# Kernel optimization log

Hardware: AMD Instinct MI355X
Metric: run time of the kernel (lower is better)

## Reference

```python
import jax, jax.numpy as jnp
from jax import lax

D_MODEL = 2048
BATCH = 4
SEQ = 2048
DEPTH = 1
DEC_BATCH = 128
DEC_SEQ = 1

BR_W = D_MODEL // 2
N_BRANCH = 3
GMLP_GROUPS = 4
CHUNK = 128
LRU_BLOCKS = 8
LRU_BLOCK = BR_W // LRU_BLOCKS
CONV_W = 4
LRU_C = 8.0
N_MEM = 256
XA_HEADS = 4
XA_HEAD_DIM = BR_W // XA_HEADS
D_FF = 5632
IN_COLS = 5 * BR_W + N_BRANCH * D_MODEL
LN_EPS = 1e-5
ALPHA = (2.0 * DEPTH) ** 0.25
BETA = (8.0 * DEPTH) ** -0.25


def layer_norm(x, g, b):
    xf = x.astype(jnp.float32)
    mu = jnp.mean(xf, axis=-1, keepdims=True)
    var = jnp.mean(jnp.square(xf - mu), axis=-1, keepdims=True)
    return ((xf - mu) * lax.rsqrt(var + LN_EPS) * g.astype(jnp.float32) + b.astype(jnp.float32)).astype(x.dtype)


def swiglu_ffn(x, w_gu, w_down):
    g, u = jnp.split(x @ w_gu, 2, axis=-1)
    return (jax.nn.silu(g) * u) @ w_down


def chunk_spatial_gate(u, v, w_s, b_s):
    bsz, t, c = v.shape
    cl = min(t, CHUNK)
    pad = (-t) % cl
    vp = jnp.pad(v, ((0, 0), (0, pad), (0, 0)))
    nc = (t + pad) // cl
    vc = vp.reshape(bsz, nc, cl, GMLP_GROUPS, c // GMLP_GROUPS)
    mask = jnp.tril(jnp.ones((cl, cl), dtype=bool))
    w = jnp.where(mask, w_s[:, :cl, :cl], jnp.zeros((), w_s.dtype))
    s = jnp.einsum('gts,bnsgc->bntgc', w, vc) + b_s[:, :cl].T[None, None, :, :, None]
    s = s.reshape(bsz, nc * cl, c)[:, :t]
    return u * s


def causal_conv(x, buf, w, b):
    t = x.shape[1]
    xp = jnp.concatenate([buf.astype(x.dtype), x], axis=1)
    out = b
    for k in range(CONV_W):
        out = out + xp[:, k:k + t] * w[k]
    return out, xp[:, -(CONV_W - 1):]


def rg_lru(x, h0, w_a, b_a, w_x, b_x, lam):
    bsz, t, c = x.shape
    xb = x.reshape(bsz, t, LRU_BLOCKS, LRU_BLOCK)
    r = jax.nn.sigmoid((jnp.einsum('btki,kij->btkj', xb, w_a).reshape(bsz, t, c) + b_a).astype(jnp.float32))
    i = jax.nn.sigmoid((jnp.einsum('btki,kij->btkj', xb, w_x).reshape(bsz, t, c) + b_x).astype(jnp.float32))
    log_a = -LRU_C * r * jax.nn.softplus(-lam.astype(jnp.float32))
    a = jnp.exp(log_a)
    bterm = jnp.sqrt(-jnp.expm1(2.0 * log_a)) * (i * x.astype(jnp.float32))
    bterm = bterm.at[:, 0].add(a[:, 0] * h0.astype(jnp.float32))

    def combine(p, q):
        a1, b1 = p
        a2, b2 = q
        return a1 * a2, a2 * b1 + b2

    _, h = lax.associative_scan(combine, (a, bterm), axis=1)
    return h.astype(x.dtype), h[:, -1].astype(x.dtype)


def cross_attention(q, k, v):
    s = jnp.einsum('bthd,bmhd->bhtm', q, k).astype(jnp.float32) * (XA_HEAD_DIM ** -0.5)
    p = jax.nn.softmax(s, axis=-1).astype(v.dtype)
    return jnp.einsum('bhtm,bmhd->bthd', p, v)


def memory_kv(mem, g, b, w_kv):
    bsz = mem.shape[0]
    k, v = jnp.split(layer_norm(mem, g, b) @ w_kv, 2, axis=-1)
    return (k.reshape(bsz, N_MEM, XA_HEADS, XA_HEAD_DIM), v.reshape(bsz, N_MEM, XA_HEADS, XA_HEAD_DIM))


def token_mixer(x, mem_k, mem_v, conv_buf, h0, p):
    bsz, t, _ = x.shape
    z = x @ p['w_in']
    u, v, rx, rg, q, gl = jnp.split(z, [BR_W, 2 * BR_W, 3 * BR_W, 4 * BR_W, 5 * BR_W], axis=-1)
    u = jax.nn.gelu(u)
    v = layer_norm(jax.nn.gelu(v), p['gmlp_ln_g'], p['gmlp_ln_b'])
    y_gmlp = chunk_spatial_gate(u, v, p['gmlp_w_s'], p['gmlp_b_s'])
    xc, new_buf = causal_conv(rx, conv_buf, p['conv_w'], p['conv_b'])
    h, h_last = rg_lru(xc, h0, p['lru_w_a'], p['lru_b_a'], p['lru_w_x'], p['lru_b_x'], p['lru_lambda'])
    y_lru = jax.nn.gelu(rg) * h
    y_xa = cross_attention(q.reshape(bsz, t, XA_HEADS, XA_HEAD_DIM), mem_k, mem_v).reshape(bsz, t, BR_W)
    ys = jnp.stack([y_gmlp, y_lru, y_xa], axis=2)
    proj = jnp.einsum('btkc,kcd->btkd', ys, p['w_branch'])
    gates = jax.nn.sigmoid(gl.reshape(bsz, t, N_BRANCH, D_MODEL) + p['gate_b'])
    merged = jnp.einsum('btkd,btkd->btd', gates, proj)
    return merged @ p['w_out'], v, new_buf, h_last


def decoder_layer(x, mem_k, mem_v, conv_buf, h0, p):
    x = layer_norm(ALPHA * x + 0.5 * swiglu_ffn(x, p['ffn1_w_gu'], p['ffn1_w_down']), p['ln1_g'], p['ln1_b'])
    m, v_rows, new_buf, h_last = token_mixer(x, mem_k, mem_v, conv_buf, h0, p)
    x = layer_norm(ALPHA * x + m, p['ln2_g'], p['ln2_b'])
    x = layer_norm(ALPHA * x + 0.5 * swiglu_ffn(x, p['ffn2_w_gu'], p['ffn2_w_down']), p['ln3_g'], p['ln3_b'])
    return x, v_rows, new_buf, h_last


def _nrm(key, shape, scale):
    return scale * jax.random.normal(key, shape, jnp.float32)


def _gain(key, shape):
    return 1.0 + _nrm(key, shape, 0.02)


def setup_inputs(seed: int = 0) -> dict:
    key = jax.random.key(seed)
    ks = list(jax.random.split(key, 48))
    L, D = DEPTH, D_MODEL
    x_prompt = _nrm(ks[0], (BATCH, SEQ, D), 1.0)
    x_sample = _nrm(ks[1], (DEC_BATCH, DEC_SEQ, D), 1.0)
    mem_prompt = _nrm(ks[2], (BATCH, N_MEM, D), 1.0)
    cache_mem_k = _nrm(ks[3], (L, DEC_BATCH, N_MEM, XA_HEADS, XA_HEAD_DIM), 1.0)
    cache_mem_v = _nrm(ks[4], (L, DEC_BATCH, N_MEM, XA_HEADS, XA_HEAD_DIM), BETA)
    state_conv = _nrm(ks[5], (L, DEC_BATCH, CONV_W - 1, BR_W), 1.0)
    state_lru_h = _nrm(ks[6], (L, DEC_BATCH, BR_W), 0.5)
    ffn1_w_gu = _nrm(ks[7], (L, D, 2 * D_FF), BETA * D ** -0.5)
    ffn1_w_down = _nrm(ks[8], (L, D_FF, D), BETA * D_FF ** -0.5)
    ln1_g = _gain(ks[9], (L, D))
    ln1_b = _nrm(ks[10], (L, D), 0.02)
    w_in = _nrm(ks[11], (L, D, IN_COLS), D ** -0.5)
    gate_b = _nrm(ks[12], (L, N_BRANCH, D), 0.1)
    gmlp_ln_g = _gain(ks[13], (L, BR_W))
    gmlp_ln_b = _nrm(ks[14], (L, BR_W), 0.02)
    gmlp_w_s = _nrm(ks[15], (L, GMLP_GROUPS, CHUNK, CHUNK), CHUNK ** -0.5)
    gmlp_b_s = 1.0 + _nrm(ks[16], (L, GMLP_GROUPS, CHUNK), 0.1)
    conv_w = _nrm(ks[17], (L, CONV_W, BR_W), CONV_W ** -0.5)
    conv_b = _nrm(ks[18], (L, BR_W), 0.02)
    lru_w_a = _nrm(ks[19], (L, LRU_BLOCKS, LRU_BLOCK, LRU_BLOCK), LRU_BLOCK ** -0.5)
    lru_b_a = _nrm(ks[20], (L, BR_W), 0.02)
    lru_w_x = _nrm(ks[21], (L, LRU_BLOCKS, LRU_BLOCK, LRU_BLOCK), LRU_BLOCK ** -0.5)
    lru_b_x = _nrm(ks[22], (L, BR_W), 0.02)
    a_c = jax.random.uniform(ks[23], (L, BR_W), jnp.float32, 0.9, 0.999)
    a_base = a_c ** (1.0 / LRU_C)
    lru_lambda = jnp.log(a_base) - jnp.log1p(-a_base)
    mem_ln_g = _gain(ks[24], (L, D))
    mem_ln_b = _nrm(ks[25], (L, D), 0.02)
    w_mem_kv = jnp.concatenate([_nrm(ks[26], (L, D, BR_W), D ** -0.5),
                                _nrm(ks[27], (L, D, BR_W), BETA * D ** -0.5)], axis=-1)
    w_branch = _nrm(ks[28], (L, N_BRANCH, BR_W, D), BETA * BR_W ** -0.5)
    w_out = _nrm(ks[29], (L, D, D), BETA * D ** -0.5)
    ln2_g = _gain(ks[30], (L, D))
    ln2_b = _nrm(ks[31], (L, D), 0.02)
    ffn2_w_gu = _nrm(ks[32], (L, D, 2 * D_FF), BETA * D ** -0.5)
    ffn2_w_down = _nrm(ks[33], (L, D_FF, D), BETA * D_FF ** -0.5)
    ln3_g = _gain(ks[34], (L, D))
    ln3_b = _nrm(ks[35], (L, D), 0.02)
    return {'x_prompt': x_prompt, 'x_sample': x_sample, 'mem_prompt': mem_prompt,
            'cache_mem_k': cache_mem_k, 'cache_mem_v': cache_mem_v,
            'state_conv': state_conv, 'state_lru_h': state_lru_h,
            'ffn1_w_gu': ffn1_w_gu, 'ffn1_w_down': ffn1_w_down, 'ln1_g': ln1_g, 'ln1_b': ln1_b,
            'w_in': w_in, 'gate_b': gate_b, 'gmlp_ln_g': gmlp_ln_g, 'gmlp_ln_b': gmlp_ln_b,
            'gmlp_w_s': gmlp_w_s, 'gmlp_b_s': gmlp_b_s, 'conv_w': conv_w, 'conv_b': conv_b,
            'lru_w_a': lru_w_a, 'lru_b_a': lru_b_a, 'lru_w_x': lru_w_x, 'lru_b_x': lru_b_x,
            'lru_lambda': lru_lambda, 'mem_ln_g': mem_ln_g, 'mem_ln_b': mem_ln_b, 'w_mem_kv': w_mem_kv,
            'w_branch': w_branch, 'w_out': w_out, 'ln2_g': ln2_g, 'ln2_b': ln2_b,
            'ffn2_w_gu': ffn2_w_gu, 'ffn2_w_down': ffn2_w_down, 'ln3_g': ln3_g, 'ln3_b': ln3_b}


def reference(x_prompt, x_sample, mem_prompt, cache_mem_k, cache_mem_v, state_conv, state_lru_h,
              ffn1_w_gu, ffn1_w_down, ln1_g, ln1_b, w_in, gate_b, gmlp_ln_g, gmlp_ln_b, gmlp_w_s, gmlp_b_s,
              conv_w, conv_b, lru_w_a, lru_b_a, lru_w_x, lru_b_x, lru_lambda, mem_ln_g, mem_ln_b, w_mem_kv,
              w_branch, w_out, ln2_g, ln2_b, ffn2_w_gu, ffn2_w_down, ln3_g, ln3_b):
    xp, xs = x_prompt, x_sample
    bsz_p = x_prompt.shape[0]
    mk_p, mv_p, cb_p, hh_p, cb_s, hh_s, vr_s = [], [], [], [], [], [], []
    for l in range(DEPTH):
        p = {'ffn1_w_gu': ffn1_w_gu[l], 'ffn1_w_down': ffn1_w_down[l], 'ln1_g': ln1_g[l], 'ln1_b': ln1_b[l],
             'w_in': w_in[l], 'gate_b': gate_b[l], 'gmlp_ln_g': gmlp_ln_g[l], 'gmlp_ln_b': gmlp_ln_b[l],
             'gmlp_w_s': gmlp_w_s[l], 'gmlp_b_s': gmlp_b_s[l], 'conv_w': conv_w[l], 'conv_b': conv_b[l],
             'lru_w_a': lru_w_a[l], 'lru_b_a': lru_b_a[l], 'lru_w_x': lru_w_x[l], 'lru_b_x': lru_b_x[l],
             'lru_lambda': lru_lambda[l], 'w_branch': w_branch[l], 'w_out': w_out[l],
             'ln2_g': ln2_g[l], 'ln2_b': ln2_b[l], 'ffn2_w_gu': ffn2_w_gu[l], 'ffn2_w_down': ffn2_w_down[l],
             'ln3_g': ln3_g[l], 'ln3_b': ln3_b[l]}
        k_p, v_p = memory_kv(mem_prompt, mem_ln_g[l], mem_ln_b[l], w_mem_kv[l])
        zbuf = jnp.zeros((bsz_p, CONV_W - 1, BR_W), xp.dtype)
        zh = jnp.zeros((bsz_p, BR_W), xp.dtype)
        xp, _, nb_p, nh_p = decoder_layer(xp, k_p, v_p, zbuf, zh, p)
        xs, vrows_s, nb_s, nh_s = decoder_layer(xs, cache_mem_k[l], cache_mem_v[l], state_conv[l], state_lru_h[l], p)
        mk_p.append(k_p)
        mv_p.append(v_p)
        cb_p.append(nb_p)
        hh_p.append(nh_p)
        cb_s.append(nb_s)
        hh_s.append(nh_s)
        vr_s.append(vrows_s)
    return (xp, xs, jnp.stack(mk_p), jnp.stack(mv_p), jnp.stack(cb_p), jnp.stack(hh_p),
            jnp.stack(cb_s), jnp.stack(hh_s), jnp.stack(vr_s))
```

## Files before the change

### kernel.hip

```cpp
#include <hip/hip_runtime.h>
#include <hip/hip_cooperative_groups.h>
#include <cstdio>
#include <cstdint>
namespace cg = cooperative_groups;

#define LAS __attribute__((address_space(3)))
typedef unsigned short bf16_t;
typedef short bf16x8 __attribute__((ext_vector_type(8)));
typedef short bf16x4 __attribute__((ext_vector_type(4)));
typedef float f32x4 __attribute__((ext_vector_type(4)));
typedef float f32x2 __attribute__((ext_vector_type(2)));
typedef unsigned u32x4 __attribute__((ext_vector_type(4)));
typedef unsigned u32x2 __attribute__((ext_vector_type(2)));

constexpr int D = 2048, FF = 5632, BW = 1024, NZ = 11264;
constexpr int MP = 8192, MS = 128, MR = MP + MS, MPAD = 8448;
constexpr int SEQ = 2048, NB = 4, NMEM = 256, NH = 4, HD = 256;
constexpr float LN_EPS = 1e-5f;
constexpr float ALPHA = 1.189207115002721f;
constexpr int NTHREADS = 512, NWAVES = 8;

constexpr int XCD_BAR_WORDS_ = 3456;
constexpr size_t al256(size_t x) { return (x + 255) & ~(size_t)255; }
constexpr size_t WS_WGU1 = 0;
// ... 296 lines not shown
                for (int m = 0; m < 4; ++m) {
                    const size_t off = (size_t)(row0 + ai * HALF + m * 16) * 1024 + c0;
#pragma unroll
                    for (int bj = 0; bj < 2; ++bj) {
                        const f32x4 v0 = acc[ai][bj][m][0], v1 = acc[ai][bj][m][1];
                        *(f32x4*)(ob + off + bj * HALF) = v0; *(f32x4*)(ob + off + bj * HALF + 4) = v1;
                        if (isk) { u32x4 w; w.x = cvt_pk_bf16(v0[0], v0[1]); w.y = cvt_pk_bf16(v0[2], v0[3]); w.z = cvt_pk_bf16(v1[0], v1[1]); w.w = cvt_pk_bf16(v1[2], v1[3]); *(u32x4*)(KB + off + bj * HALF) = w; }
                    }
                }
        } else {
#pragma unroll
            for (int ai = 0; ai < 2; ++ai)
#pragma unroll
                for (int m = 0; m < 4; ++m) {
                    bf16_t* rowp = VT + (size_t)(row0 + ai * HALF + m * 16) * 1024 + col0;
#pragma unroll
                    for (int bj = 0; bj < 2; ++bj) {
                        const f32x4 v0 = acc[ai][bj][m][0], v1 = acc[ai][bj][m][1];
                        u32x4 w; w.x = cvt_pk_bf16(v0[0], v0[1]); w.y = cvt_pk_bf16(v0[2], v0[3]); w.z = cvt_pk_bf16(v1[0], v1[1]); w.w = cvt_pk_bf16(v1[2], v1[3]);
                        *(u32x4*)(rowp + bj * HALF) = w;
                    }
                }
        }
    }
};
struct EpiMerge {
    static constexpr bool PERM = false;
    const bf16_t* Z; float* MG; bf16_t* MB;
    template <int KI> __device__ __forceinline__ void body(const f32x4 (&acc)[2][2][4][2], const Unit& u, int wr, int wc, int fr, int fq) const {
        const int row0 = u.pm * BM + wr * 64 + fr, col0 = u.pn * BM + wc * 32 + 4 * fq;
#pragma unroll
        for (int ai = 0; ai < 2; ++ai)
#pragma unroll
            for (int m2 = 0; m2 < 2; ++m2) {
                u32x2 gw[2][2][2]; f32x4 mg[2][2][2];
#pragma unroll
                for (int mm = 0; mm < 2; ++mm)
#pragma unroll
                    for (int bj = 0; bj < 2; ++bj)
#pragma unroll
                        for (int n = 0; n < 2; ++n) {
                            const int r = row0 + ai * HALF + (2 * m2 + mm) * 16;
                            gw[mm][bj][n] = *(const u32x2*)(Z + (size_t)r * NZ + 5120 + KI * 2048 + col0 + bj * HALF + n * 16);
                            if (KI > 0) mg[mm][bj][n] = *(const f32x4*)(MG + (size_t)r * D + col0 + bj * HALF + n * 16);
                        }
#pragma unroll
                for (int mm = 0; mm < 2; ++mm)
#pragma unroll
                    for (int bj = 0; bj < 2; ++bj)
#pragma unroll
                        for (int n = 0; n < 2; ++n) {
                            const int r = row0 + ai * HALF + (2 * m2 + mm) * 16;
                            const size_t off = (size_t)r * D + col0 + bj * HALF + n * 16;
                            const u32x2 g2 = gw[mm][bj][n];
                            f32x4 v = (f32x4){bflo(g2.x), bfhi(g2.x), bflo(g2.y), bfhi(g2.y)} * acc[ai][bj][2 * m2 + mm][n];
                            if (KI > 0) v += mg[mm][bj][n];
                            if (KI < 2) *(f32x4*)(MG + off) = v;
                            else { u32x2 w; w.x = cvt_pk_bf16(v[0], v[1]); w.y = cvt_pk_bf16(v[2], v[3]); *(u32x2*)(MB + off) = w; }
                        }
            }
    }
    __device__ __forceinline__ void operator()(const f32x4 (&acc)[2][2][4][2], const Unit& u, int wr, int wc, int fr, int fq) const {
        if (u.kind == 0) body<0>(acc, u, wr, wc, fr, fq); else if (u.kind == 1) body<1>(acc, u, wr, wc, fr, fq); else body<2>(acc, u, wr, wc, fr, fq);
    }
};
}

#ifndef PHMASK
#define PHMASK 0xFFFFFFFFu
#endif
#ifndef GREP
#define GREP 1
#endif
#ifndef NREP
#define NREP 1
#endif
#define PHON(n) (((PHMASK) >> (n)) & 1u)
#define LDS_WAIT() asm volatile("s_waitcnt lgkmcnt(0)" ::: "memory")

__device__ __forceinline__ void transpose_item(const float* W, int N, bf16_t* WT, int ldk, int k0, int n0, int dst_row0, LAS float* scr, int lane) {
    f32x4 v[8];
    const int n4 = (lane & 7) * 4, kr = lane >> 3;
#pragma unroll
    for (int i = 0; i < 8; ++i) v[i] = *(const f32x4*)(W + (size_t)(k0 + kr + 8 * i) * N + n0 + n4);
#pragma unroll
    for (int i = 0; i < 8; ++i) { LAS float* d = scr + (kr + 8 * i) * 33 + n4; d[0] = v[i][0]; d[1] = v[i][1]; d[2] = v[i][2]; d[3] = v[i][3]; }
    LDS_WAIT(); asm volatile("" ::: "memory");
    const int c = lane & 7;
#pragma unroll
    for (int j = 0; j < 4; ++j) { const int n = (lane >> 3) + 8 * j; const LAS float* s = scr + (8 * c) * 33 + n;
        u32x4 o; o.x = cvt_pk_bf16(s[0 * 33], s[1 * 33]); o.y = cvt_pk_bf16(s[2 * 33], s[3 * 33]); o.z = cvt_pk_bf16(s[4 * 33], s[5 * 33]); o.w = cvt_pk_bf16(s[6 * 33], s[7 * 33]);
        *(u32x4*)(WT + (size_t)(dst_row0 + n) * ldk + k0 + 8 * c) = o; }
    LDS_WAIT(); asm volatile("" ::: "memory");
}
__device__ __forceinline__ void ln_row(const float* yrow, const float* g, const float* b, float* of, bf16_t* ob, int lane) {
    f32x4 v[8]; float s = 0.f;
#pragma unroll
    for (int j = 0; j < 8; ++j) { v[j] = *(const f32x4*)(yrow + 4 * lane + 256 * j); s += (v[j][0] + v[j][1]) + (v[j][2] + v[j][3]); }
    const float mean = wave_sum(s) * (1.f / D); float s2 = 0.f;
#pragma unroll
    for (int j = 0; j < 8; ++j) { v[j] = v[j] - mean; s2 += (v[j][0] * v[j][0] + v[j][1] * v[j][1]) + (v[j][2] * v[j][2] + v[j][3] * v[j][3]); }
    const float rstd = 1.0f / sqrtf(wave_sum(s2) * (1.f / D) + LN_EPS);
#pragma unroll
    for (int j = 0; j < 8; ++j) {
        const f32x4 gg = *(const f32x4*)(g + 4 * lane + 256 * j), bb = *(const f32x4*)(b + 4 * lane + 256 * j);
        const f32x4 o = v[j] * rstd * gg + bb;
        if (of) *(f32x4*)(of + 4 * lane + 256 * j) = o;
        if (ob) { u32x2 w; w.x = cvt_pk_bf16(o[0], o[1]); w.y = cvt_pk_bf16(o[2], o[3]); *(u32x2*)(ob + 4 * lane + 256 * j) = w; }
    }
}

#define XB_TMO      128
#define XB_XCNT(j)  (256  + 64 * (j))
#define XB_XSUB(j)  (1280 + 64 * (j))
#define XB_XGEN(j)  (2304 + 64 * (j))
#define XB_TOP      3328
#define XB_TOPGEN   3392
#define XCD_BAR_WORDS 3456
#define XB_SPIN_CAP (1u << 22)
__device__ __forceinline__ unsigned xb_ld(unsigned* p)              { return __hip_atomic_load(p, __ATOMIC_RELAXED, __HIP_MEMORY_SCOPE_AGENT); }
__device__ __forceinline__ unsigned xb_add(unsigned* p, unsigned v) { return __hip_atomic_fetch_add(p, v, __ATOMIC_RELAXED, __HIP_MEMORY_SCOPE_AGENT); }
__device__ __forceinline__ unsigned xb_xcc_id() { return (unsigned)__builtin_amdgcn_s_getreg((3 << 11) | 20) & 0xFu; }
#define XB_SPIN(cond, bar) do { unsigned _sp = 0; while (cond) { __builtin_amdgcn_s_sleep(1); \
    if ((++_sp & 255u) == 0u) { if (xb_ld(&(bar)[XB_TMO])) break; if (_sp > XB_SPIN_CAP) { atomicAdd(&(bar)[XB_TMO], 1u); break; } } } } while (0)
struct XcdBarrier { unsigned* bar; unsigned x; volatile LAS unsigned* st; };
__device__ __forceinline__ XcdBarrier xcd_barrier_post(unsigned* bar, volatile LAS unsigned* st) {
    XcdBarrier b; b.bar = bar; b.x = xb_xcc_id(); b.st = st;
    if (threadIdx.x == 0) st[2] = xb_add(&bar[XB_XCNT(b.x)], 1u);
    return b;
}
__device__ __forceinline__ void xcd_barrier_complete(unsigned* bar, unsigned x, unsigned& nloc, unsigned& nx, unsigned& uniform8) {
    const unsigned G = gridDim.x * gridDim.y * gridDim.z;
    unsigned sum, cnt, mine, sp = 0u;
    for (;;) {
        sum = 0u; cnt = 0u; mine = 0u; uniform8 = 1u;
#pragma unroll
        for (unsigned j = 0; j < 16; ++j) { const unsigned c = xb_ld(&bar[XB_XCNT(j)]); sum += c; cnt += (c > 0u) ? 1u : 0u; mine = (j == x) ? c : mine; if (c != ((j < 8u) ? (G >> 3) : 0u)) uniform8 = 0u; }
        if (sum == G) break;
        __builtin_amdgcn_s_sleep(1);
        if ((++sp & 255u) == 0u) { if (xb_ld(&bar[XB_TMO])) break; if (sp > XB_SPIN_CAP) { atomicAdd(&bar[XB_TMO], 1u); break; } }
    }
    nloc = mine > 0u ? mine : 1u; nx = cnt > 0u ? cnt : 1u;
}
__device__ __forceinline__ void xcd_barrier(const XcdBarrier& b) {
    asm volatile("s_waitcnt vmcnt(0)" ::: "memory");
    __syncthreads();
    if (threadIdx.x == 0) {
        unsigned* bar = b.bar;
        __builtin_amdgcn_s_waitcnt(0);
        const unsigned G_ = gridDim.x; unsigned nloc = b.st[0], nx = b.st[1];
        if (nloc == 0u) { unsigned u8; xcd_barrier_complete(bar, b.x, nloc, nx, u8); b.st[0] = nloc; b.st[1] = nx; b.st[3] = ((G_ & 7u) == 0u) ? u8 : 0u; }
        const unsigned old = xb_add(&bar[XB_XSUB(b.x)], 1u);
        const unsigned gen = old / nloc;
        if (old + 1u == (gen + 1u) * nloc) {
            __builtin_amdgcn_fence(__ATOMIC_RELEASE, "agent");
            asm volatile("s_waitcnt vmcnt(0)" ::: "memory");
            const unsigned og = xb_add(&bar[XB_TOP], 1u);
            const unsigned tg = og / nx;
            if (og + 1u == (tg + 1u) * nx) xb_add(&bar[XB_TOPGEN], 1u);
            else XB_SPIN(xb_ld(&bar[XB_TOPGEN]) == tg, bar);
            __builtin_amdgcn_fence(__ATOMIC_ACQUIRE, "agent");
            xb_add(&bar[XB_XGEN(b.x)], 1u);
            asm volatile("s_waitcnt vmcnt(0)" ::: "memory");
        } else {
            XB_SPIN(xb_ld(&bar[XB_XGEN(b.x)]) == gen, bar);
            __builtin_amdgcn_fence(__ATOMIC_ACQUIRE, "agent");
            asm volatile("s_waitcnt vmcnt(0)" ::: "memory");
        }
    }
    __syncthreads();
}

template <int MODE>
__device__ __forceinline__ void skinny(LAS unsigned char* lds, int bid, int G, int wave, int lane, const bf16_t* A, int lda, const bf16_t* Bt, int ldb, int K,
                                       float* Ys, const float* res, float alpha, float scale, const bf16_t* Zs, bf16_t* MBs) {
    const int fr = lane & 15, fq = lane >> 4, tw = wave & 3, kh = wave >> 2;
    LAS f32x4* red = (LAS f32x4*)lds;
    for (int T0 = bid * 4; T0 < 1024; T0 += G * 4) {
        const int T = T0 + tw, rt = T >> 7, ct = T & 127;
        f32x4 tot = (f32x4){0.f, 0.f, 0.f, 0.f};
        if (MODE == 0) {
            const int kb = kh * (K / 2);
            const bf16_t* ap = A + (size_t)(rt * 16 + fr) * lda + kb + fq * 8;
            const bf16_t* bp = Bt + (size_t)(ct * 16 + fr) * ldb + kb + fq * 8;
#pragma unroll 16
            for (int ks = 0; ks < K / 64; ++ks) {
                const bf16x8 af = *(const bf16x8*)(ap + ks * 32), bfv = *(const bf16x8*)(bp + ks * 32);
                tot = __builtin_amdgcn_mfma_f32_16x16x32_bf16(bfv, af, tot, 0, 0, 0);
            }
        } else {
#pragma unroll
            for (int k = 0; k < 3; ++k) {
                const int kb = kh * (BW / 2);
                const bf16_t* ap = A + (size_t)(rt * 16 + fr) * lda + k * BW + kb + fq * 8;
                const bf16_t* bp = Bt + (size_t)k * D * BW + (size_t)(ct * 16 + fr) * ldb + kb + fq * 8;
                f32x4 acc = (f32x4){0.f, 0.f, 0.f, 0.f};
#pragma unroll 8
                for (int ks = 0; ks < BW / 64; ++ks) {
                    const bf16x8 af = *(const bf16x8*)(ap + ks * 32), bfv = *(const bf16x8*)(bp + ks * 32);
                    acc = __builtin_amdgcn_mfma_f32_16x16x32_bf16(bfv, af, acc, 0, 0, 0);
                }
                const u32x2 gw = *(const u32x2*)(Zs + (size_t)(rt * 16 + fr) * NZ + 5120 + k * 2048 + ct * 16 + 4 * fq);
                tot += acc * (f32x4){bflo(gw.x), bfhi(gw.x), bflo(gw.y), bfhi(gw.y)};
            }
        }
        if (kh == 1) red[tw * 64 + lane] = tot;
        __syncthreads();
        if (kh == 0) {
            tot += red[tw * 64 + lane];
            const size_t off = (size_t)(rt * 16 + fr) * D + ct * 16 + 4 * fq;
            if (MODE == 0) { const f32x4 xv = *(const f32x4*)(res + off); *(f32x4*)(Ys + off) = xv * alpha + tot * scale; }
            else { u32x2 w; w.x = cvt_pk_bf16(tot[0], tot[1]); w.y = cvt_pk_bf16(tot[2], tot[3]); *(u32x2*)(MBs + off) = w; }
        }
        __syncthreads();
    }
}

#define WGU1 ((bf16_t*)(P.ws + WS_WGU1))
#define WD1 ((bf16_t*)(P.ws + WS_WD1))
#define WIN ((bf16_t*)(P.ws + WS_WIN))
#define WKV ((bf16_t*)(P.ws + WS_WKV))
#define WBR ((bf16_t*)(P.ws + WS_WBR))
#define WOUT ((bf16_t*)(P.ws + WS_WOUT))
#define WGU2 ((bf16_t*)(P.ws + WS_WGU2))
#define WD2 ((bf16_t*)(P.ws + WS_WD2))
#define WLRU ((bf16_t*)(P.ws + WS_WLRU))
#define WSP ((bf16_t*)(P.ws + WS_WSP))
#define XB ((bf16_t*)(P.ws + WS_XB))
#define Z ((bf16_t*)(P.ws + WS_ZH))
#define H ((bf16_t*)(P.ws + WS_ZH))
#define Y ((float*)(P.ws + WS_Y))
#define X1 ((float*)(P.ws + WS_X1))
#define VP ((bf16_t*)(P.ws + WS_VP))
#define HL ((float*)(P.ws + WS_HL))
// ... 3 lines not shown
#define MEMLN ((bf16_t*)(P.ws + WS_MEMLN))
#define KB ((bf16_t*)(P.ws + WS_KB))
#define VT ((bf16_t*)(P.ws + WS_VT))
__device__ __forceinline__ void p5d_sample_attn(const Params& P, LAS unsigned char* lds, int bid, int G, int tid_in) {
    int tid = tid_in; asm volatile("" : "+v"(tid));
    const int lane = tid & 63, wave = __builtin_amdgcn_readfirstlane(tid >> 6);

        LAS float* sS = (LAS float*)(lds + 131072);
        LAS float* sO = (LAS float*)(lds + 131072 + 1024);
        const int vb = (G % 8 == 0) ? (bid & 7) * (G >> 3) + (bid >> 3) : bid;
        for (int it = vb; it < 512; it += G) {
            const int b = it >> 2, h = it & 3;
            const u32x2 qw = *(const u32x2*)(Z + (size_t)(MP + b) * NZ + 4096 + h * HD + 4 * lane);
            const f32x4 q = (f32x4){bflo(qw.x), bfhi(qw.x), bflo(qw.y), bfhi(qw.y)};
            const float* kbase = P.in[I_CK] + ((size_t)(b * NMEM + 32 * wave) * NH + h) * HD + 4 * lane;
            const float* vbase = P.in[I_CV] + ((size_t)(b * NMEM + 32 * wave) * NH + h) * HD + 4 * lane;
            float d[32];
#pragma unroll
            for (int mi = 0; mi < 32; ++mi) {
                const f32x4 kv = __builtin_nontemporal_load((const f32x4*)(kbase + (size_t)mi * (NH * HD)));
                d[mi] = (kv[0] * q[0] + kv[1] * q[1]) + (kv[2] * q[2] + kv[3] * q[3]);
                if (mi == 15) asm volatile("" ::: "memory");
            }
#pragma unroll
            for (int i = 0; i < 16; ++i) { const bool hi = (lane & 32) != 0; const float snd = hi ? d[i] : d[i + 16], kp = hi ? d[i + 16] : d[i]; d[i] = kp + __shfl_xor(snd, 32); }
#pragma unroll
            for (int i = 0; i < 8; ++i) { const bool hi = (lane & 16) != 0; const float snd = hi ? d[i] : d[i + 8], kp = hi ? d[i + 8] : d[i]; d[i] = kp + __shfl_xor(snd, 16); }
#pragma unroll
            for (int i = 0; i < 4; ++i) { const bool hi = (lane & 8) != 0; const float snd = hi ? d[i] : d[i + 4], kp = hi ? d[i + 4] : d[i]; d[i] = kp + __shfl_xor(snd, 8); }
#pragma unroll
            for (int i = 0; i < 2; ++i) { const bool hi = (lane & 4) != 0; const float snd = hi ? d[i] : d[i + 2], kp = hi ? d[i + 2] : d[i]; d[i] = kp + __shfl_xor(snd, 4); }
            { const bool hi = (lane & 2) != 0; const float snd = hi ? d[0] : d[1], kp = hi ? d[1] : d[0]; d[0] = kp + __shfl_xor(snd, 2); }
            d[0] += __shfl_xor(d[0], 1);
            if ((lane & 1) == 0) sS[32 * wave + (lane >> 1)] = d[0] * 0.0625f;
            f32x4 vv[16];
#pragma unroll
            for (int mi = 0; mi < 16; ++mi) vv[mi] = __builtin_nontemporal_load((const f32x4*)(vbase + (size_t)mi * (NH * HD)));
            __syncthreads();
            float mx = fmaxf(fmaxf(sS[lane], sS[lane + 64]), fmaxf(sS[lane + 128], sS[lane + 192]));
            mx = wave_max(mx);
            float sm = __expf(sS[lane] - mx) + __expf(sS[lane + 64] - mx) + __expf(sS[lane + 128] - mx) + __expf(sS[lane + 192] - mx);
            sm = wave_sum(sm);
            const float inv = 1.0f / sm;
            f32x4 o = (f32x4){0.f, 0.f, 0.f, 0.f};
            f32x4 vw[16];
#pragma unroll
            for (int mi = 0; mi < 16; ++mi) vw[mi] = __builtin_nontemporal_load((const f32x4*)(vbase + (size_t)(16 + mi) * (NH * HD)));
#pragma unroll
            for (int mi = 0; mi < 16; ++mi) { const float p = __expf(sS[32 * wave + mi] - mx) * inv; o += vv[mi] * p; }
#pragma unroll
            for (int mi = 0; mi < 16; ++mi) { const float p = __expf(sS[32 * wave + 16 + mi] - mx) * inv; o += vw[mi] * p; }
            *(LAS f32x4*)(sO + wave * 256 + 4 * lane) = o;
            __syncthreads();
            if (tid < 256) {
                float a = 0.f;
#pragma unroll
                for (int w = 0; w < 8; ++w) a += sO[w * 256 + tid];
                YS[(size_t)(MP + b) * 3072 + 2048 + h * HD + tid] = (bf16_t)(cvt_pk_bf16(a, 0.f) & 0xffffu);
            }
            __syncthreads();
        }
}

__global__ void __launch_bounds__(NTHREADS, 2) fwd_kernel(Params P) {
    extern __shared__ __attribute__((aligned(16))) unsigned char lds_raw[];
    LAS unsigned char* lds = (LAS unsigned char*)lds_raw;
    cg::grid_group grid = cg::this_grid();
    const int tid = threadIdx.x, lane = tid & 63, wave = __builtin_amdgcn_readfirstlane(tid >> 6);
    const int G = gridDim.x, bid = blockIdx.x;
    const int gw = bid * NWAVES + wave, NGW = G * NWAVES;
    float* out = P.out;
    volatile LAS unsigned* bst = (volatile LAS unsigned*)(lds + LDS_BYTES - 64);
    if (tid == 0) { bst[0] = 0u; bst[1] = 0u; }
    __syncthreads();
    const XcdBarrier gbar = xcd_barrier_post((unsigned*)(P.ws + WS_BAR), bst);
#define GRID_BAR() xcd_barrier(gbar)

    if (PHON(0)) {
        LAS float* scr = (LAS float*)(lds + wave * 16384);
        constexpr int IT_GU = (D / 64) * (NZ / 32), IT_DN = (FF / 64) * (D / 32), IT_SQ = (D / 64) * (D / 32), IT_BR = (BW / 64) * (D / 32), IT_LR = 2 * 4;
        constexpr int IT_TOTAL = 3 * IT_GU + 2 * IT_DN + 2 * IT_SQ + 3 * IT_BR + 16 * IT_LR;
        for (int it = gw; it < IT_TOTAL; it += NGW) {
            int r = it; const float* W; bf16_t* WT; int N, ldk, mode = 0;
            if (r < IT_GU) { W = P.in[I_GU1]; WT = WGU1; N = NZ; ldk = D; mode = 1; }
            else if ((r -= IT_GU) < IT_DN) { W = P.in[I_DN1]; WT = WD1; N = D; ldk = FF; }
            else if ((r -= IT_DN) < IT_GU) { W = P.in[I_WIN]; WT = WIN; N = NZ; ldk = D; }
            else if ((r -= IT_GU) < IT_SQ) { W = P.in[I_WKV]; WT = WKV; N = D; ldk = D; }
            else if ((r -= IT_SQ) < 3 * IT_BR) { const int k = r / IT_BR; r -= k * IT_BR; W = P.in[I_WBR] + (size_t)k * BW * D; WT = WBR + (size_t)k * D * BW; N = D; ldk = BW; }
            else if ((r -= 3 * IT_BR) < IT_SQ) { W = P.in[I_WOUT]; WT = WOUT; N = D; ldk = D; }
            else if ((r -= IT_SQ) < IT_GU) { W = P.in[I_GU2]; WT = WGU2; N = NZ; ldk = D; mode = 1; }
            else if ((r -= IT_GU) < IT_DN) { W = P.in[I_DN2]; WT = WD2; N = D; ldk = FF; }
            else { r -= IT_DN; const int m = r / IT_LR; r -= m * IT_LR; const int k = m >> 1, x = m & 1;
                W = (x ? P.in[I_LWX] : P.in[I_LWA]) + (size_t)k * 128 * 128; WT = WLRU + (size_t)k * 256 * 128 + x * 128 * 128; N = 128; ldk = 128; }
            const int nblk = N / 32, kb = r / nblk, nb = r % nblk, n0 = 32 * nb;
            int dr = n0;
            if (mode == 1) dr = (n0 < FF) ? (n0 / 128) * 256 + (n0 % 128) : ((n0 - FF) / 128) * 256 + 128 + ((n0 - FF) % 128);
            transpose_item(W, N, WT, ldk, 64 * kb, n0, dr, scr, lane);
        }
        for (int i = gw * 64 + lane; i < 4 * 128 * 128; i += NGW * 64) { const int t = (i >> 7) & 127, s = i & 127; const float w = P.in[I_WS][i]; WSP[i] = (bf16_t)(cvt_pk_bf16(s <= t ? w : 0.f, 0.f) & 0xffffu); }
        for (size_t i = (size_t)gw * 64 + lane; i < (size_t)MPAD * D / 8; i += (size_t)NGW * 64) {
            const size_t e = i * 8; const int r = (int)(e / D);
            u32x4 w = (u32x4){0u, 0u, 0u, 0u};
            if (r < MR) { const float* src = (r < MP) ? P.in[I_XP] + e : P.in[I_XS] + (e - (size_t)MP * D);
                const f32x4 a = *(const f32x4*)src, b = *(const f32x4*)(src + 4);
                w.x = cvt_pk_bf16(a[0], a[1]); w.y = cvt_pk_bf16(a[2], a[3]); w.z = cvt_pk_bf16(b[0], b[1]); w.w = cvt_pk_bf16(b[2], b[3]); }
            *(u32x4*)(XB + e) = w;
        }
        for (int r = gw; r < 1024; r += NGW) ln_row(P.in[I_MEM] + (size_t)r * D, P.in[I_MLNG], P.in[I_MLNB], nullptr, MEMLN + (size_t)r * D, lane);
    }
    if (P.ws == nullptr) grid.sync();
    GRID_BAR();
    const int vc = bst[3] ? (int)(bst[2] * 8u + gbar.x) : bid;

    if (PHON(1)) {
        pg8::PlainSched S{XB, WGU1, 33, 44, D, D, G, vc};
        pg8::EpiSwiglu E{H, FF};
        pg8::gemm_phase<pg8::PlainSched, pg8::EpiSwiglu, true, true>(lds, D, D, D, S, E);
    }
    GRID_BAR();
    if (PHON(2)) {
        skinny<0>(lds, bid, G, wave, lane, H + (size_t)MP * FF, FF, WD1, FF, FF, Y + (size_t)MP * D, P.in[I_XS], ALPHA, 0.5f, nullptr, nullptr);
        pg8::PlainSched S{H, WD1, 32, 8, FF, FF, G, vc};
        pg8::EpiResid E{Y, P.in[I_XP], ALPHA, 0.5f};
        pg8::gemm_phase<pg8::PlainSched, pg8::EpiResid, true, true>(lds, FF, FF, FF, S, E);
    }
    GRID_BAR();
    if (PHON(3)) for (int r = gw; r < MR; r += NGW) ln_row(Y + (size_t)r * D, P.in[I_LN1G], P.in[I_LN1B], X1 + (size_t)r * D, XB + (size_t)r * D, lane);
    GRID_BAR();

    if (PHON(4)) {
        LAS float* gbl = (LAS float*)(lds + 131072);
        for (int i = tid; i < 3 * D / 4; i += NTHREADS) *(LAS f32x4*)(gbl + 4 * i) = *(const f32x4*)(P.in[I_GATEB] + 4 * i);
        __syncthreads();
        pg8::WinSched S{XB, WIN, MEMLN, WKV, G, vc};
        pg8::EpiWin E{Z, gbl, out + O_MK, out + O_MV, KB, VT};
        pg8::gemm_phase<pg8::WinSched, pg8::EpiWin, true, true>(lds, D, D, D, S, E);
    }
    GRID_BAR();

    const bool dfirst_ = ((bid >> 5) & 1) != 0;
    if (dfirst_ && PHON(8)) p5d_sample_attn(P, lds, bid, G, tid);
    if (PHON(5)) for (int r = gw; r < MR; r += NGW) {
        const bf16_t* zr = Z + (size_t)r * NZ + 1024;
        float v[16]; float s = 0.f;
#pragma unroll
        for (int h = 0; h < 2; ++h) { const u32x4 w = *(const u32x4*)(zr + 8 * lane + 512 * h);
            v[8 * h + 0] = bflo(w.x); v[8 * h + 1] = bfhi(w.x); v[8 * h + 2] = bflo(w.y); v[8 * h + 3] = bfhi(w.y); v[8 * h + 4] = bflo(w.z); v[8 * h + 5] = bfhi(w.z); v[8 * h + 6] = bflo(w.w); v[8 * h + 7] = bfhi(w.w); }
#pragma unroll
        for (int j = 0; j < 16; ++j) s += v[j];
        const float mean = wave_sum(s) * (1.f / BW); float s2 = 0.f;
#pragma unroll
        for (int j = 0; j < 16; ++j) { v[j] -= mean; s2 += v[j] * v[j]; }
        const float rstd = 1.0f / sqrtf(wave_sum(s2) * (1.f / BW) + LN_EPS);
#pragma unroll
        for (int h = 0; h < 2; ++h) {
            const int c0 = 8 * lane + 512 * h; float o[8];
#pragma unroll
            for (int j = 0; j < 8; ++j) o[j] = v[8 * h + j] * rstd * P.in[I_GLNG][c0 + j] + P.in[I_GLNB][c0 + j];
            u32x4 w; w.x = cvt_pk_bf16(o[0], o[1]); w.y = cvt_pk_bf16(o[2], o[3]); w.z = cvt_pk_bf16(o[4], o[5]); w.w = cvt_pk_bf16(o[6], o[7]);
            *(u32x4*)(VP + (size_t)r * BW + c0) = w;
            if (r >= MP) { float* ov = out + O_VS + (size_t)(r - MP) * BW + c0; *(f32x4*)ov = (f32x4){o[0], o[1], o[2], o[3]}; *(f32x4*)(ov + 4) = (f32x4){o[4], o[5], o[6], o[7]}; }
        }
    }
    if (PHON(6)) {
        LAS bf16_t* XCB = (LAS bf16_t*)lds;
        LAS float* AARR = (LAS float*)lds;
        LAS float* XCF = (LAS float*)(lds + 65536);
        for (int it = bid; it < 65 * 8; it += G) {
            const int c = it >> 3, k = it & 7; const bool smp = (c == 64);
            const int r0 = c * 128, ch0 = k * 128;
            int lane_o = lane; asm volatile("" : "+v"(lane_o));
            const int fr = lane_o & 15, fq = lane_o >> 4, rh = wave >> 2, cq = wave & 3;
            bf16x8 wfr[4][4];
            {
                const bf16_t* wb = WLRU + (size_t)k * 256 * 128;
#pragma unroll
                for (int ct = 0; ct < 4; ++ct)
#pragma unroll
                    for (int ks = 0; ks < 4; ++ks) wfr[ct][ks] = *(const bf16x8*)(wb + (size_t)((ct >> 1) * 128 + 32 * cq + 16 * (ct & 1) + fr) * 128 + ks * 32 + fq * 8);
            }
            LAS float* prm = (LAS float*)(lds + 131072 + 4096);
            if (tid < 128) { prm[tid] = P.in[I_LBA][ch0 + tid]; prm[128 + tid] = P.in[I_LBX][ch0 + tid]; prm[256 + tid] = __logf(1.0f + __expf(-P.in[I_LAM][ch0 + tid])); }
            {
                const int c4 = (tid & 31) * 4, rg = tid >> 5;
                const int ch = ch0 + c4;
                const f32x4 w0 = *(const f32x4*)(P.in[I_CONVW] + 0 * BW + ch), w1 = *(const f32x4*)(P.in[I_CONVW] + 1 * BW + ch), w2 = *(const f32x4*)(P.in[I_CONVW] + 2 * BW + ch), w3 = *(const f32x4*)(P.in[I_CONVW] + 3 * BW + ch);
                const f32x4 cb = *(const f32x4*)(P.in[I_CONVB] + ch);
                if (!smp) {
                    const bool first = ((c & 15) == 0);
                    const int rs = rg * 8;
                    const bool hist = !(first && rs == 0);
                    u32x2 zr[11];
#pragma unroll
                    for (int i = 0; i < 11; ++i) { zr[i] = (u32x2){0u, 0u}; if (i >= 3 || hist) zr[i] = *(const u32x2*)(Z + (size_t)(r0 + rs - 3 + i) * NZ + 2048 + ch); }
#define ZF(i) ((f32x4){bflo(zr[i].x), bfhi(zr[i].x), bflo(zr[i].y), bfhi(zr[i].y)})
#pragma unroll
                    for (int i = 0; i < 8; ++i) {
                        const int row = rs + i;
                        const f32x4 x0 = ZF(i + 3);
                        const f32x4 xc = cb + w3 * x0 + w2 * ZF(i + 2) + w1 * ZF(i + 1) + w0 * ZF(i);
                        *(LAS f32x4*)(XCF + row * 128 + c4) = xc;
                        u32x2 w; w.x = cvt_pk_bf16(xc[0], xc[1]); w.y = cvt_pk_bf16(xc[2], xc[3]);
                        *(LAS u32x2*)(XCB + row * 136 + c4) = w;
                        if ((c & 15) == 15 && row >= 125) *(f32x4*)(out + O_CP + (size_t)((c >> 4) * 3 + (row - 125)) * BW + ch) = x0;
                    }
#undef ZF
                } else {
#pragma unroll 4
                    for (int i = 0; i < 8; ++i) {
                        const int row = rg * 8 + i;
                        const float* sc = P.in[I_SCONV] + (size_t)row * 3 * BW + ch;
                        const f32x4 b0 = *(const f32x4*)sc, b1 = *(const f32x4*)(sc + BW), b2 = *(const f32x4*)(sc + 2 * BW);
                        const u32x2 a = *(const u32x2*)(Z + (size_t)(MP + row) * NZ + 2048 + ch);
                        const f32x4 x0 = (f32x4){bflo(a.x), bfhi(a.x), bflo(a.y), bfhi(a.y)};
                        const f32x4 xc = cb + w3 * x0 + w2 * b2 + w1 * b1 + w0 * b0;
                        *(LAS f32x4*)(XCF + row * 128 + c4) = xc;
                        u32x2 w; w.x = cvt_pk_bf16(xc[0], xc[1]); w.y = cvt_pk_bf16(xc[2], xc[3]);
// ... 153 lines not shown
        {
            f32x2 pa[15], hh[15];
#pragma unroll
            for (int j = 0; j < 15; ++j) { pa[j] = (f32x2){1.f, 1.f}; hh[j] = (f32x2){0.f, 0.f};
                if (j < n) { pa[j] = *(const f32x2*)(SUM + (size_t)((cb + j) * 2 + 0) * BW + ch); hh[j] = *(const f32x2*)(SUM + (size_t)((cb + j) * 2 + 1) * BW + ch); } }
#pragma unroll
            for (int j = 0; j < 15; ++j) carry = pa[j] * carry + hh[j];
        }
#pragma unroll 8
        for (int i = 0; i < 32; ++i) {
            const int r = c * 128 + rq * 32 + i;
            const f32x2 hl = *(const f32x2*)(HL + (size_t)r * BW + ch), ac = *(const f32x2*)(AC + (size_t)r * BW + ch);
            const f32x2 hv = hl + ac * carry;
            const unsigned rw = *(const unsigned*)(Z + (size_t)r * NZ + 3072 + ch);
            *(unsigned*)(YS + (size_t)r * 3072 + 1024 + ch) = cvt_pk_bf16(bflo(rw) * hv[0], bfhi(rw) * hv[1]);
            if (n == 15 && rq == 3 && i == 31) *(f32x2*)(out + O_HP + (size_t)(c >> 4) * BW + ch) = hv;
        }
    }
    if (PHON(10)) {
        LAS bf16_t* VL = (LAS bf16_t*)lds;
        for (int e = bid * NTHREADS + tid; e < MS * BW / 2; e += G * NTHREADS) {
            const int r = e / (BW / 2), c2 = (e % (BW / 2)) * 2, g = c2 >> 8;
            const float w00 = P.in[I_WS][(size_t)g * 128 * 128], b0 = P.in[I_BS][g * 128];
            const unsigned vw = *(const unsigned*)(VP + (size_t)(MP + r) * BW + c2), uw = *(const unsigned*)(Z + (size_t)(MP + r) * NZ + c2);
            *(unsigned*)(YS + (size_t)(MP + r) * 3072 + c2) = cvt_pk_bf16(bflo(uw) * (w00 * bflo(vw) + b0), bfhi(uw) * (w00 * bfhi(vw) + b0));
        }
        for (int it = bid; it < 256; it += G) {
            const int g = it & 3, cn = it >> 2;
            const int r0 = cn * 128;
            __syncthreads();
            {
                u32x4 vt8[8];
#pragma unroll
                for (int i = 0; i < 8; ++i) { const int e = tid + i * NTHREADS, s = e >> 5, c8 = (e & 31) * 8; vt8[i] = *(const u32x4*)(VP + (size_t)(r0 + s) * BW + g * 256 + c8); }
#pragma unroll
                for (int i = 0; i < 8; ++i) { const int e = tid + i * NTHREADS, s = e >> 5, c8 = (e & 31) * 8; *(LAS u32x4*)(VL + s * 264 + c8) = vt8[i]; }
            }
            __syncthreads();
            const int fr = lane & 15, fq = lane >> 4;
            bf16x8 vf[2][4];
#pragma unroll
            for (int ct = 0; ct < 2; ++ct)
#pragma unroll
                for (int ks = 0; ks < 4; ++ks) {
                    bf16x8 t;
#pragma unroll
                    for (int j = 0; j < 8; ++j) t[j] = (short)VL[(ks * 32 + fq * 8 + j) * 264 + (2 * wave + ct) * 16 + fr];
                    vf[ct][ks] = t;
                }
            const bf16_t* wsp = WSP + (size_t)g * 128 * 128;
            u32x2 uwp[8][2];
#pragma unroll
            for (int tt = 0; tt < 8; ++tt)
#pragma unroll
                for (int ct = 0; ct < 2; ++ct) uwp[tt][ct] = *(const u32x2*)(Z + (size_t)(r0 + tt * 16 + fr) * NZ + g * 256 + (2 * wave + ct) * 16 + 4 * fq);
#pragma unroll
            for (int tt = 0; tt < 8; ++tt) {
                f32x4 o0 = (f32x4){0.f, 0.f, 0.f, 0.f}, o1 = o0;
#pragma unroll
                for (int ks = 0; ks < 4; ++ks) {
                    const bf16x8 wf = *(const bf16x8*)(wsp + (size_t)(tt * 16 + fr) * 128 + ks * 32 + fq * 8);
                    o0 = __builtin_amdgcn_mfma_f32_16x16x32_bf16(vf[0][ks], wf, o0, 0, 0, 0);
                    o1 = __builtin_amdgcn_mfma_f32_16x16x32_bf16(vf[1][ks], wf, o1, 0, 0, 0);
                }
                if ((tt & 3) == 3) asm volatile("" ::: "memory");
                const int t = tt * 16 + fr; const float bs = P.in[I_BS][g * 128 + t];
                const size_t r = (size_t)(r0 + t);
#pragma unroll
                for (int ct = 0; ct < 2; ++ct) {
                    const f32x4 o = ct ? o1 : o0;
                    const int cc = g * 256 + (2 * wave + ct) * 16 + 4 * fq;
                    const u32x2 uw = uwp[tt][ct];
                    u32x2 w; w.x = cvt_pk_bf16(bflo(uw.x) * (o[0] + bs), bfhi(uw.x) * (o[1] + bs)); w.y = cvt_pk_bf16(bflo(uw.y) * (o[2] + bs), bfhi(uw.y) * (o[3] + bs));
                    *(u32x2*)(YS + r * 3072 + cc) = w;
                }
            }
        }
        __syncthreads();
    }
    GRID_BAR();

    if (PHON(11)) {
        skinny<1>(lds, bid, G, wave, lane, YS + (size_t)MP * 3 * BW, 3 * BW, WBR, BW, BW, nullptr, nullptr, 0.f, 0.f, Z + (size_t)MP * NZ, XB + (size_t)MP * D);
        pg8::BranchSched S{YS, WBR, G, vc};
        pg8::EpiMerge E{Z, Y, XB};
        pg8::gemm_phase<pg8::BranchSched, pg8::EpiMerge, true, true>(lds, BW, 3 * BW, BW, S, E);
    }
    GRID_BAR();
    if (PHON(12)) {
        skinny<0>(lds, bid, G, wave, lane, XB + (size_t)MP * D, D, WOUT, D, D, Y + (size_t)MP * D, X1 + (size_t)MP * D, ALPHA, 1.0f, nullptr, nullptr);
        pg8::PlainSched S{XB, WOUT, 32, 8, D, D, G, vc};
        pg8::EpiResid E{Y, X1, ALPHA, 1.0f};
        pg8::gemm_phase<pg8::PlainSched, pg8::EpiResid, true, true>(lds, D, D, D, S, E);
    }
    GRID_BAR();
    if (PHON(13)) for (int r = gw; r < MR; r += NGW) ln_row(Y + (size_t)r * D, P.in[I_LN2G], P.in[I_LN2B], X1 + (size_t)r * D, XB + (size_t)r * D, lane);
    GRID_BAR();
    if (PHON(14)) {
        pg8::PlainSched S{XB, WGU2, 33, 44, D, D, G, vc};
        pg8::EpiSwiglu E{H, FF};
        pg8::gemm_phase<pg8::PlainSched, pg8::EpiSwiglu, true, true>(lds, D, D, D, S, E);
    }
    GRID_BAR();
    if (PHON(15)) {
        skinny<0>(lds, bid, G, wave, lane, H + (size_t)MP * FF, FF, WD2, FF, FF, Y + (size_t)MP * D, X1 + (size_t)MP * D, ALPHA, 0.5f, nullptr, nullptr);
        pg8::PlainSched S{H, WD2, 32, 8, FF, FF, G, vc};
        pg8::EpiResid E{Y, X1, ALPHA, 0.5f};
        pg8::gemm_phase<pg8::PlainSched, pg8::EpiResid, true, true>(lds, FF, FF, FF, S, E);
    }
    GRID_BAR();
    if (PHON(16)) for (int r = gw; r < MR; r += NGW) ln_row(Y + (size_t)r * D, P.in[I_LN3G], P.in[I_LN3B], out + O_Y + (size_t)r * D, nullptr, lane);
}

extern "C" void kernel_launch(void* const* d_in, const int* in_sizes, int n_in, void* d_out, int out_size, void* d_ws, size_t ws_size, hipStream_t stream) {
    static int grid = 0;
    if (grid == 0) {
        if (n_in != 35 || (size_t)out_size != O_END || ws_size < WS_END) { fprintf(stderr, "kernel_launch: unexpected shapes: n_in %d out %d (want %zu) ws %zu (need %zu)\n", n_in, out_size, (size_t)O_END, ws_size, (size_t)WS_END); grid = -1; return; }
        int dev = 0, cus = 0, per_cu = 0;
        hipGetDevice(&dev);
        hipDeviceGetAttribute(&cus, hipDeviceAttributeMultiprocessorCount, dev);
        hipFuncSetAttribute((const void*)fwd_kernel, hipFuncAttributeMaxDynamicSharedMemorySize, LDS_BYTES);
        hipOccupancyMaxActiveBlocksPerMultiprocessor(&per_cu, (const void*)fwd_kernel, NTHREADS, LDS_BYTES);
        if (per_cu < 1) { fprintf(stderr, "kernel_launch: occupancy query says %d blocks/CU\n", per_cu); per_cu = 1; }
        (void)hipGetLastError();
        grid = cus;
    }
    if (grid < 0) return;
    Params p{};
    for (int i = 0; i < 35; ++i) p.in[i] = (const float*)d_in[i];
    p.out = (float*)d_out; p.ws = (unsigned char*)d_ws;
    (void)hipMemsetAsync((char*)d_ws + WS_BAR, 0, (size_t)XCD_BAR_WORDS_ * 4, stream);
    void* args[] = {&p};
    hipError_t e = hipLaunchCooperativeKernel((const void*)fwd_kernel, dim3(grid), dim3(NTHREADS), args, LDS_BYTES, stream);
    if (e != hipSuccess) fprintf(stderr, "cooperative launch failed: %s (grid %d)\n", hipGetErrorString(e), grid);
}
```

Measured before the change: 2.041 ms.

## Drop XCD-aware virtual block ids, reorder weight transposes, use nontemporal source loads

Removes the per-XCD virtual block-id remapping (vc) that the GEMM schedulers used for L2 locality and passes the plain block id instead, simplifying the barrier bookkeeping. The weight-transpose prologue now converts the first SwiGLU gate/up weight last, so it is the most recently written data and more likely still cache-resident when phase 1 starts. The fp32 weight and activation source reads in the prologue become nontemporal loads so they are meant to pollute the cache less. Losing the XCD-aware tile mapping could reduce L2 reuse across the GEMM phases.

Measured after the change: 1.990 ms. 1.03x faster.

```diff
diff --git a/kernel.hip b/kernel.hip
--- a/kernel.hip
+++ b/kernel.hip
@@ -402,7 +402,7 @@
     f32x4 v[8];
     const int n4 = (lane & 7) * 4, kr = lane >> 3;
 #pragma unroll
-    for (int i = 0; i < 8; ++i) v[i] = *(const f32x4*)(W + (size_t)(k0 + kr + 8 * i) * N + n0 + n4);
+    for (int i = 0; i < 8; ++i) v[i] = __builtin_nontemporal_load((const f32x4*)(W + (size_t)(k0 + kr + 8 * i) * N + n0 + n4));
 #pragma unroll
     for (int i = 0; i < 8; ++i) { LAS float* d = scr + (kr + 8 * i) * 33 + n4; d[0] = v[i][0]; d[1] = v[i][1]; d[2] = v[i][2]; d[3] = v[i][3]; }
     LDS_WAIT(); asm volatile("" ::: "memory");
@@ -446,16 +446,16 @@
 struct XcdBarrier { unsigned* bar; unsigned x; volatile LAS unsigned* st; };
 __device__ __forceinline__ XcdBarrier xcd_barrier_post(unsigned* bar, volatile LAS unsigned* st) {
     XcdBarrier b; b.bar = bar; b.x = xb_xcc_id(); b.st = st;
-    if (threadIdx.x == 0) st[2] = xb_add(&bar[XB_XCNT(b.x)], 1u);
+    if (threadIdx.x == 0) (void)xb_add(&bar[XB_XCNT(b.x)], 1u);
     return b;
 }
-__device__ __forceinline__ void xcd_barrier_complete(unsigned* bar, unsigned x, unsigned& nloc, unsigned& nx, unsigned& uniform8) {
+__device__ __forceinline__ void xcd_barrier_complete(unsigned* bar, unsigned x, unsigned& nloc, unsigned& nx) {
     const unsigned G = gridDim.x * gridDim.y * gridDim.z;
     unsigned sum, cnt, mine, sp = 0u;
     for (;;) {
-        sum = 0u; cnt = 0u; mine = 0u; uniform8 = 1u;
-#pragma unroll
-        for (unsigned j = 0; j < 16; ++j) { const unsigned c = xb_ld(&bar[XB_XCNT(j)]); sum += c; cnt += (c > 0u) ? 1u : 0u; mine = (j == x) ? c : mine; if (c != ((j < 8u) ? (G >> 3) : 0u)) uniform8 = 0u; }
+        sum = 0u; cnt = 0u; mine = 0u;
+#pragma unroll
+        for (unsigned j = 0; j < 16; ++j) { const unsigned c = xb_ld(&bar[XB_XCNT(j)]); sum += c; cnt += (c > 0u) ? 1u : 0u; mine = (j == x) ? c : mine; }
         if (sum == G) break;
         __builtin_amdgcn_s_sleep(1);
         if ((++sp & 255u) == 0u) { if (xb_ld(&bar[XB_TMO])) break; if (sp > XB_SPIN_CAP) { atomicAdd(&bar[XB_TMO], 1u); break; } }
@@ -468,8 +468,8 @@
     if (threadIdx.x == 0) {
         unsigned* bar = b.bar;
         __builtin_amdgcn_s_waitcnt(0);
-        const unsigned G_ = gridDim.x; unsigned nloc = b.st[0], nx = b.st[1];
-        if (nloc == 0u) { unsigned u8; xcd_barrier_complete(bar, b.x, nloc, nx, u8); b.st[0] = nloc; b.st[1] = nx; b.st[3] = ((G_ & 7u) == 0u) ? u8 : 0u; }
+        unsigned nloc = b.st[0], nx = b.st[1];
+        if (nloc == 0u) { xcd_barrier_complete(bar, b.x, nloc, nx); b.st[0] = nloc; b.st[1] = nx; }
         const unsigned old = xb_add(&bar[XB_XSUB(b.x)], 1u);
         const unsigned gen = old / nloc;
         if (old + 1u == (gen + 1u) * nloc) {
@@ -639,16 +639,16 @@
         constexpr int IT_TOTAL = 3 * IT_GU + 2 * IT_DN + 2 * IT_SQ + 3 * IT_BR + 16 * IT_LR;
         for (int it = gw; it < IT_TOTAL; it += NGW) {
             int r = it; const float* W; bf16_t* WT; int N, ldk, mode = 0;
-            if (r < IT_GU) { W = P.in[I_GU1]; WT = WGU1; N = NZ; ldk = D; mode = 1; }
-            else if ((r -= IT_GU) < IT_DN) { W = P.in[I_DN1]; WT = WD1; N = D; ldk = FF; }
+            if (r < IT_DN) { W = P.in[I_DN1]; WT = WD1; N = D; ldk = FF; }
             else if ((r -= IT_DN) < IT_GU) { W = P.in[I_WIN]; WT = WIN; N = NZ; ldk = D; }
             else if ((r -= IT_GU) < IT_SQ) { W = P.in[I_WKV]; WT = WKV; N = D; ldk = D; }
             else if ((r -= IT_SQ) < 3 * IT_BR) { const int k = r / IT_BR; r -= k * IT_BR; W = P.in[I_WBR] + (size_t)k * BW * D; WT = WBR + (size_t)k * D * BW; N = D; ldk = BW; }
             else if ((r -= 3 * IT_BR) < IT_SQ) { W = P.in[I_WOUT]; WT = WOUT; N = D; ldk = D; }
             else if ((r -= IT_SQ) < IT_GU) { W = P.in[I_GU2]; WT = WGU2; N = NZ; ldk = D; mode = 1; }
             else if ((r -= IT_GU) < IT_DN) { W = P.in[I_DN2]; WT = WD2; N = D; ldk = FF; }
-            else { r -= IT_DN; const int m = r / IT_LR; r -= m * IT_LR; const int k = m >> 1, x = m & 1;
+            else if ((r -= IT_DN) < 16 * IT_LR) { const int m = r / IT_LR; r -= m * IT_LR; const int k = m >> 1, x = m & 1;
                 W = (x ? P.in[I_LWX] : P.in[I_LWA]) + (size_t)k * 128 * 128; WT = WLRU + (size_t)k * 256 * 128 + x * 128 * 128; N = 128; ldk = 128; }
+            else { r -= 16 * IT_LR; W = P.in[I_GU1]; WT = WGU1; N = NZ; ldk = D; mode = 1; }
             const int nblk = N / 32, kb = r / nblk, nb = r % nblk, n0 = 32 * nb;
             int dr = n0;
             if (mode == 1) dr = (n0 < FF) ? (n0 / 128) * 256 + (n0 % 128) : ((n0 - FF) / 128) * 256 + 128 + ((n0 - FF) % 128);
@@ -659,7 +659,7 @@
             const size_t e = i * 8; const int r = (int)(e / D);
             u32x4 w = (u32x4){0u, 0u, 0u, 0u};
             if (r < MR) { const float* src = (r < MP) ? P.in[I_XP] + e : P.in[I_XS] + (e - (size_t)MP * D);
-                const f32x4 a = *(const f32x4*)src, b = *(const f32x4*)(src + 4);
+                const f32x4 a = __builtin_nontemporal_load((const f32x4*)src), b = __builtin_nontemporal_load((const f32x4*)(src + 4));
                 w.x = cvt_pk_bf16(a[0], a[1]); w.y = cvt_pk_bf16(a[2], a[3]); w.z = cvt_pk_bf16(b[0], b[1]); w.w = cvt_pk_bf16(b[2], b[3]); }
             *(u32x4*)(XB + e) = w;
         }
@@ -667,17 +667,16 @@
     }
     if (P.ws == nullptr) grid.sync();
     GRID_BAR();
-    const int vc = bst[3] ? (int)(bst[2] * 8u + gbar.x) : bid;
 
     if (PHON(1)) {
-        pg8::PlainSched S{XB, WGU1, 33, 44, D, D, G, vc};
+        pg8::PlainSched S{XB, WGU1, 33, 44, D, D, G, bid};
         pg8::EpiSwiglu E{H, FF};
         pg8::gemm_phase<pg8::PlainSched, pg8::EpiSwiglu, true, true>(lds, D, D, D, S, E);
     }
     GRID_BAR();
     if (PHON(2)) {
         skinny<0>(lds, bid, G, wave, lane, H + (size_t)MP * FF, FF, WD1, FF, FF, Y + (size_t)MP * D, P.in[I_XS], ALPHA, 0.5f, nullptr, nullptr);
-        pg8::PlainSched S{H, WD1, 32, 8, FF, FF, G, vc};
+        pg8::PlainSched S{H, WD1, 32, 8, FF, FF, G, bid};
         pg8::EpiResid E{Y, P.in[I_XP], ALPHA, 0.5f};
         pg8::gemm_phase<pg8::PlainSched, pg8::EpiResid, true, true>(lds, FF, FF, FF, S, E);
     }
@@ -689,7 +688,7 @@
         LAS float* gbl = (LAS float*)(lds + 131072);
         for (int i = tid; i < 3 * D / 4; i += NTHREADS) *(LAS f32x4*)(gbl + 4 * i) = *(const f32x4*)(P.in[I_GATEB] + 4 * i);
         __syncthreads();
-        pg8::WinSched S{XB, WIN, MEMLN, WKV, G, vc};
+        pg8::WinSched S{XB, WIN, MEMLN, WKV, G, bid};
         pg8::EpiWin E{Z, gbl, out + O_MK, out + O_MV, KB, VT};
         pg8::gemm_phase<pg8::WinSched, pg8::EpiWin, true, true>(lds, D, D, D, S, E);
     }
@@ -1009,14 +1008,14 @@
 
     if (PHON(11)) {
         skinny<1>(lds, bid, G, wave, lane, YS + (size_t)MP * 3 * BW, 3 * BW, WBR, BW, BW, nullptr, nullptr, 0.f, 0.f, Z + (size_t)MP * NZ, XB + (size_t)MP * D);
-        pg8::BranchSched S{YS, WBR, G, vc};
+        pg8::BranchSched S{YS, WBR, G, bid};
         pg8::EpiMerge E{Z, Y, XB};
         pg8::gemm_phase<pg8::BranchSched, pg8::EpiMerge, true, true>(lds, BW, 3 * BW, BW, S, E);
     }
     GRID_BAR();
     if (PHON(12)) {
         skinny<0>(lds, bid, G, wave, lane, XB + (size_t)MP * D, D, WOUT, D, D, Y + (size_t)MP * D, X1 + (size_t)MP * D, ALPHA, 1.0f, nullptr, nullptr);
-        pg8::PlainSched S{XB, WOUT, 32, 8, D, D, G, vc};
+        pg8::PlainSched S{XB, WOUT, 32, 8, D, D, G, bid};
         pg8::EpiResid E{Y, X1, ALPHA, 1.0f};
         pg8::gemm_phase<pg8::PlainSched, pg8::EpiResid, true, true>(lds, D, D, D, S, E);
     }
@@ -1024,14 +1023,14 @@
     if (PHON(13)) for (int r = gw; r < MR; r += NGW) ln_row(Y + (size_t)r * D, P.in[I_LN2G], P.in[I_LN2B], X1 + (size_t)r * D, XB + (size_t)r * D, lane);
     GRID_BAR();
     if (PHON(14)) {
-        pg8::PlainSched S{XB, WGU2, 33, 44, D, D, G, vc};
+        pg8::PlainSched S{XB, WGU2, 33, 44, D, D, G, bid};
         pg8::EpiSwiglu E{H, FF};
         pg8::gemm_phase<pg8::PlainSched, pg8::EpiSwiglu, true, true>(lds, D, D, D, S, E);
     }
     GRID_BAR();
     if (PHON(15)) {
         skinny<0>(lds, bid, G, wave, lane, H + (size_t)MP * FF, FF, WD2, FF, FF, Y + (size_t)MP * D, X1 + (size_t)MP * D, ALPHA, 0.5f, nullptr, nullptr);
-        pg8::PlainSched S{H, WD2, 32, 8, FF, FF, G, vc};
+        pg8::PlainSched S{H, WD2, 32, 8, FF, FF, G, bid};
         pg8::EpiResid E{Y, X1, ALPHA, 0.5f};
         pg8::gemm_phase<pg8::PlainSched, pg8::EpiResid, true, true>(lds, FF, FF, FF, S, E);
     }
```
